# Performance work log

Hardware: AMD Instinct MI355X
Metric: run time of the kernel (lower is better)

## Reference

```python
"""Hybrid decoder layer with parallel head groups (Hymba-style integration).

One pre-norm residual layer: RMSNorm -> ONE combined input projection whose
columns are partitioned between two head groups that read the same normalised
input:
  group A: differential attention (8 heads, each two 64-d softmax maps whose
           difference, weighted by a learned lambda, mixes 128-d values;
           per-head RMSNorm and (1 - lambda_init) scaling), causal, ALiBi.
  group B: sliding-window (128) grouped-query attention (16 q heads, 4 kv
           heads) with learned per-head attention sinks, banded blocks, ALiBi.
The group outputs are concatenated (1024 + 1024 = 2048) into ONE output
projection and added to the residual. Then RMSNorm -> dense SwiGLU FFN ->
residual add. A final RMSNorm closes the trunk.

Inputs:  x (BATCH, SEQ, D_MODEL) float32 plus per-layer parameters.
Output:  (BATCH, SEQ, D_MODEL).
"""
import math
import jax, jax.numpy as jnp
from jax import lax
import numpy as np

D_MODEL = 2048
BATCH = 8
SEQ = 2048
DEPTH = 1

HEAD_DIM = 64
MIX_WIDTH = D_MODEL
DIFF_WIDTH = MIX_WIDTH // 2
DIFF_HEADS = DIFF_WIDTH // (2 * HEAD_DIM)
SWA_WIDTH = MIX_WIDTH - DIFF_WIDTH
SWA_Q_HEADS = SWA_WIDTH // HEAD_DIM
SWA_KV_HEADS = SWA_Q_HEADS // 4
SWA_GROUP = SWA_Q_HEADS // SWA_KV_HEADS
WINDOW = 128
Q_BLOCK = 128
D_FF = -(-8 * D_MODEL // (3 * 256)) * 256
RMS_EPS = 1e-5

DIFF_Q_COLS = DIFF_HEADS * 2 * HEAD_DIM
DIFF_K_COLS = DIFF_HEADS * 2 * HEAD_DIM
DIFF_V_COLS = DIFF_HEADS * 2 * HEAD_DIM
SWA_Q_COLS = SWA_Q_HEADS * HEAD_DIM
SWA_K_COLS = SWA_KV_HEADS * HEAD_DIM
SWA_V_COLS = SWA_KV_HEADS * HEAD_DIM
IN_COLS = DIFF_Q_COLS + DIFF_K_COLS + DIFF_V_COLS + SWA_Q_COLS + SWA_K_COLS + SWA_V_COLS


def alibi_slopes(n_heads):
    return np.array([2.0 ** (-8.0 * (h + 1) / n_heads) for h in range(n_heads)], dtype=np.float32)


def lambda_init_fn(layer_idx):
    return 0.8 - 0.6 * math.exp(-0.3 * layer_idx)


def rmsnorm(x, w):
    xf = x.astype(jnp.float32)
    y = xf * lax.rsqrt(jnp.mean(xf * xf, axis=-1, keepdims=True) + RMS_EPS)
    return (y * w.astype(jnp.float32)).astype(x.dtype)


def diff_attention(q, k, v, lq1, lk1, lq2, lk2, subln_w, lambda_init):
    B, S = q.shape[0], q.shape[1]
    nblk = S // Q_BLOCK
    lam = (jnp.exp(jnp.sum(lq1.astype(jnp.float32) * lk1.astype(jnp.float32)))
           - jnp.exp(jnp.sum(lq2.astype(jnp.float32) * lk2.astype(jnp.float32)))
           + lambda_init)
    slopes = jnp.asarray(alibi_slopes(DIFF_HEADS))
    scale = HEAD_DIM ** -0.5
    kpos = jnp.arange(S)
    qb = q.reshape(B, nblk, Q_BLOCK, DIFF_HEADS, 2, HEAD_DIM).transpose(1, 0, 2, 3, 4, 5)

    def one_block(args):
        qblk, n = args
        qpos = n * Q_BLOCK + jnp.arange(Q_BLOCK)
        s = jnp.einsum('bqhcd,bkhcd->bhcqk', qblk, k).astype(jnp.float32) * scale
        dist = (qpos[:, None] - kpos[None, :]).astype(jnp.float32)
        s = s - slopes[None, :, None, None, None] * dist
        s = jnp.where(dist >= 0, s, -jnp.inf)
        p = jax.nn.softmax(s, axis=-1)
        a = p[:, :, 0] - lam * p[:, :, 1]
        return jnp.einsum('bhqk,bkhe->bqhe', a.astype(v.dtype), v)

    o = lax.map(one_block, (qb, jnp.arange(nblk)))
    o = o.transpose(1, 0, 2, 3, 4).reshape(B, S, DIFF_HEADS, 2 * HEAD_DIM)
    o = rmsnorm(o, subln_w) * (1.0 - lambda_init)
    return o.reshape(B, S, DIFF_HEADS * 2 * HEAD_DIM)


def swa_sink_attention(q, k, v, sinks):
    B, S = q.shape[0], q.shape[1]
    nblk = S // WINDOW
    scale = HEAD_DIM ** -0.5
    qb = q.reshape(B, nblk, WINDOW, SWA_KV_HEADS, SWA_GROUP, HEAD_DIM)

    def band(t):
        tp = jnp.pad(t, ((0, 0), (WINDOW, 0), (0, 0), (0, 0)))
        tb = tp.reshape(B, nblk + 1, WINDOW, SWA_KV_HEADS, HEAD_DIM)
        return jnp.concatenate([tb[:, :-1], tb[:, 1:]], axis=2)

    kb, vb = band(k), band(v)
    s = jnp.einsum('bnqhgd,bnkhd->bnhgqk', qb, kb).astype(jnp.float32) * scale
    i = jnp.arange(WINDOW)[:, None]
    j = jnp.arange(2 * WINDOW)[None, :]
    dist = WINDOW + i - j
    blk = jnp.arange(nblk)[:, None, None]
    valid = (dist >= 0) & (dist < WINDOW) & (blk * WINDOW - WINDOW + j >= 0)
    slopes = jnp.asarray(alibi_slopes(SWA_Q_HEADS)).reshape(SWA_KV_HEADS, SWA_GROUP)
    s = s - slopes[:, :, None, None] * dist.astype(jnp.float32)
    s = jnp.where(valid[None, :, None, None], s, -jnp.inf)
    sink = jnp.broadcast_to(
        sinks.astype(jnp.float32).reshape(SWA_KV_HEADS, SWA_GROUP)[None, None, :, :, None, None],
        s.shape[:-1] + (1,))
    p = jax.nn.softmax(jnp.concatenate([s, sink], axis=-1), axis=-1)[..., :-1]
    o = jnp.einsum('bnhgqk,bnkhd->bnqhgd', p.astype(v.dtype), vb)
    return o.reshape(B, S, SWA_Q_HEADS * HEAD_DIM)


def setup_inputs(seed: int = 0) -> dict:
    key = jax.random.key(seed)
    ks = jax.random.split(key, 16)
    f32 = jnp.float32
    nrm = lambda k, shape, s: jax.random.normal(k, shape, f32) * s
    return {
        "x": nrm(ks[0], (BATCH, SEQ, D_MODEL), 1.0),
        "attn_norm_w": 1.0 + nrm(ks[1], (DEPTH, D_MODEL), 0.02),
        "w_in": nrm(ks[2], (DEPTH, D_MODEL, IN_COLS), D_MODEL ** -0.5),
        "lambda_q1": nrm(ks[3], (DEPTH, HEAD_DIM), 0.1),
        "lambda_k1": nrm(ks[4], (DEPTH, HEAD_DIM), 0.1),
        "lambda_q2": nrm(ks[5], (DEPTH, HEAD_DIM), 0.1),
        "lambda_k2": nrm(ks[6], (DEPTH, HEAD_DIM), 0.1),
        "subln_w": 1.0 + nrm(ks[7], (DEPTH, 2 * HEAD_DIM), 0.02),
        "sinks": nrm(ks[8], (DEPTH, SWA_Q_HEADS), 0.5),
        "w_out": nrm(ks[9], (DEPTH, MIX_WIDTH, D_MODEL), MIX_WIDTH ** -0.5),
        "ffn_norm_w": 1.0 + nrm(ks[10], (DEPTH, D_MODEL), 0.02),
        "w_gate": nrm(ks[11], (DEPTH, D_MODEL, D_FF), D_MODEL ** -0.5),
        "w_up": nrm(ks[12], (DEPTH, D_MODEL, D_FF), D_MODEL ** -0.5),
        "w_down": nrm(ks[13], (DEPTH, D_FF, D_MODEL), D_FF ** -0.5),
        "final_norm_w": 1.0 + nrm(ks[14], (D_MODEL,), 0.02),
    }


def reference(x, attn_norm_w, w_in, lambda_q1, lambda_k1, lambda_q2, lambda_k2, subln_w,
              sinks, w_out, ffn_norm_w, w_gate, w_up, w_down, final_norm_w):
    B, S = x.shape[0], x.shape[1]
    splits = np.cumsum([DIFF_Q_COLS, DIFF_K_COLS, DIFF_V_COLS, SWA_Q_COLS, SWA_K_COLS]).tolist()
    for l in range(DEPTH):
        lambda_init = lambda_init_fn(l)
        h = rmsnorm(x, attn_norm_w[l])
        proj = jnp.einsum('bsd,dc->bsc', h, w_in[l])
        qa, ka, va, qs, ksw, vs = jnp.split(proj, splits, axis=-1)
        oa = diff_attention(
            qa.reshape(B, S, DIFF_HEADS, 2, HEAD_DIM),
            ka.reshape(B, S, DIFF_HEADS, 2, HEAD_DIM),
            va.reshape(B, S, DIFF_HEADS, 2 * HEAD_DIM),
            lambda_q1[l], lambda_k1[l], lambda_q2[l], lambda_k2[l], subln_w[l], lambda_init)
        ob = swa_sink_attention(
            qs.reshape(B, S, SWA_Q_HEADS, HEAD_DIM),
            ksw.reshape(B, S, SWA_KV_HEADS, HEAD_DIM),
            vs.reshape(B, S, SWA_KV_HEADS, HEAD_DIM),
            sinks[l])
        mixed = jnp.concatenate([oa, ob], axis=-1)
        x = x + jnp.einsum('bsc,cd->bsd', mixed, w_out[l])
        h = rmsnorm(x, ffn_norm_w[l])
        g = jnp.einsum('bsd,df->bsf', h, w_gate[l])
        u = jnp.einsum('bsd,df->bsf', h, w_up[l])
        x = x + jnp.einsum('bsf,fd->bsd', jax.nn.silu(g) * u, w_down[l])
    return rmsnorm(x, final_norm_w)
```

## Files before the change

kernel.hip:

```cpp
#include <hip/hip_runtime.h>
#include <hip/hip_cooperative_groups.h>
#include <hip/hip_bf16.h>
#include <cstdio>
#include <cstdint>
#include <cmath>
namespace cg = cooperative_groups;
#define MK_N_LAUNCHES 1
namespace pg8 {
#define PG8_LAS __attribute__((address_space(3)))
typedef unsigned short bf16_t;
typedef short bf16x8 __attribute__((ext_vector_type(8)));
typedef float f32x4 __attribute__((ext_vector_type(4)));
typedef unsigned u32x4 __attribute__((ext_vector_type(4)));
constexpr int BM = 256, BK = 64, HALF = 128, HTB = HALF * BK * 2  , STAGE_BYTES = 8 * HTB, NXCD = 8, WGM = 8;

__host__ __device__ __forceinline__ int lds_byte(int r, int c) { const int st = (r >> 4) * 2 + (c >> 5), rr = r & 15, cc = c & 31, ob = rr * 64 + cc * 2; return st * 1024 + (ob ^ (((ob >> 9) & 1) << 5)); }
__host__ __device__ __forceinline__ void stage_rc(int b, int& R, int& C) { const int st = b / 1024, sb = b % 1024, swz = sb ^ (((sb >> 9) & 1) << 5); R = (st >> 1) * 16 + swz / 64; C = (st & 1) * 32 + (swz % 64) / 2; }
__host__ __device__ __forceinline__ int perm32(int rho) { const int n = rho >> 4, i = rho & 15; return 8 * (i >> 2) + 4 * n + (i & 3); }

struct Unit { int pm, pn; };
struct Gemm { const bf16_t* A; const bf16_t* Bt; int M, N, K; };

struct StaticOrder {
    int nM, nN, nwg, G, c;
// ... 89 lines not shown
#define PG8_LDB(dst, b, h) do { _Pragma("unroll") for (int n = 0; n < 2; ++n) _Pragma("unroll") for (int k = 0; k < 2; ++k) dst[n][k] = *(const PG8_LAS bf16x8*)(lds + PG8_SB(b, h) + boff + n * 2048 + k * 1024); } while (0)
#define PG8_MMA(ai, bj, At, Bt) do { __builtin_amdgcn_s_setprio(1); _Pragma("unroll") for (int m = 0; m < 4; ++m) _Pragma("unroll") for (int n = 0; n < 2; ++n) _Pragma("unroll") for (int k = 0; k < 2; ++k) \
        acc[ai][bj][m][n] = __builtin_amdgcn_mfma_f32_16x16x32_bf16(Bt[n][k], At[m][k], acc[ai][bj][m][n], 0, 0, 0); __builtin_amdgcn_s_setprio(0); } while (0)
#define PG8_WAIT_V(n) asm volatile("s_waitcnt vmcnt(" #n ")" ::: "memory")
#define PG8_WAIT_L(n) asm volatile("s_waitcnt lgkmcnt(" #n ")" ::: "memory")
#define PG8_BAR __builtin_amdgcn_s_barrier()
#define PG8_SCHED __builtin_amdgcn_sched_barrier(0)
    Unit cur, nxt; int ui = 0;
    if (!S.next(0, cur)) return;
    f32x4 acc[2][2][4][2];
#pragma unroll
    for (int a = 0; a < 2; ++a)
#pragma unroll
        for (int b = 0; b < 2; ++b)
#pragma unroll
            for (int m = 0; m < 4; ++m)
#pragma unroll
                for (int n = 0; n < 2; ++n) acc[a][b][m][n] = (f32x4){0.f, 0.f, 0.f, 0.f};
    bf16x8 At[4][2], B0[2][2], B1[2][2];
    const char* cA = (const char*)g.A + (size_t)cur.pm * tstep; const char* cB = (const char*)g.Bt + (size_t)cur.pn * tstep;
    S.a_ready(cur);
    if constexpr (SP2) {
        PG8_STAGE(PG8_SB(0, 0), cB, voffB); PG8_STAGE(PG8_SB(0, 1), cB + hstep, voffB); PG8_STAGE(PG8_SA(0, 0), cA, voffA); PG8_STAGE(PG8_SA(0, 1), cA + hstep, voffA);
        if (wr == 1) PG8_BAR;
        PG8_WAIT_V(2); PG8_BAR;
        PG8_STAGE(PG8_SB(1, 0), cB + kstep, voffB); PG8_STAGE(PG8_SA(1, 0), cA + kstep, voffA); PG8_STAGE(PG8_SB(1, 1), cB + hstep + kstep, voffB);
        PG8_WAIT_V(6); PG8_BAR;
    } else {
        PG8_STAGE(PG8_SB(0, 0), cB, voffB); PG8_STAGE(PG8_SA(0, 0), cA, voffA); PG8_STAGE(PG8_SB(0, 1), cB + hstep, voffB); PG8_STAGE(PG8_SA(0, 1), cA + hstep, voffA);
        if (wr == 1) PG8_BAR;
        PG8_WAIT_V(4); PG8_BAR;
        PG8_STAGE(PG8_SB(1, 0), cB + kstep, voffB); PG8_STAGE(PG8_SA(1, 0), cA + kstep, voffA); PG8_STAGE(PG8_SB(1, 1), cB + hstep + kstep, voffB);
        PG8_WAIT_V(6); PG8_BAR;
    }
    for (;;) {
        const bool has_next = S.next(ui + 1, nxt);
        const char* nA = has_next ? (const char*)g.A + (size_t)nxt.pm * tstep : cA; const char* nB = has_next ? (const char*)g.Bt + (size_t)nxt.pn * tstep : cB;
        for (int t = 0; t < nt; t += 2) {
            const bool last = (t == nt - 2);
            const char* a1 = cA + (size_t)(t + 1) * kstep;
            const char* a2 = last ? nA : cA + (size_t)(t + 2) * kstep; const char* b2 = last ? nB : cB + (size_t)(t + 2) * kstep;
            const char* a3 = a2 + kstep; const char* b3 = b2 + kstep;
            if (last && has_next) S.a_ready(nxt);
            if constexpr (SP2) {
            PG8_LDB(B0, 0, 0); PG8_LDB(B1, 0, 1); PG8_SCHED; PG8_LDA(At, 0, 0); PG8_STAGE(PG8_SA(1, 1), a1 + hstep, voffA);
            PG8_WAIT_V(8); PG8_WAIT_L(0); PG8_BAR; PG8_MMA(0, 0, At, B0); PG8_MMA(0, 1, At, B1); PG8_BAR; PG8_SCHED;
            PG8_LDA(At, 0, 1); PG8_STAGE(PG8_SB(0, 0), b2, voffB); PG8_STAGE(PG8_SB(0, 1), b2 + hstep, voffB); PG8_STAGE(PG8_SA(0, 0), a2, voffA);
            PG8_WAIT_V(8); PG8_WAIT_L(0); PG8_BAR; PG8_MMA(1, 0, At, B0); PG8_MMA(1, 1, At, B1); PG8_BAR; PG8_SCHED;
            PG8_LDB(B0, 1, 0); PG8_LDB(B1, 1, 1); PG8_SCHED; PG8_LDA(At, 1, 0); PG8_STAGE(PG8_SA(0, 1), a2 + hstep, voffA);
            PG8_WAIT_V(8); PG8_WAIT_L(0); PG8_BAR; PG8_MMA(0, 0, At, B0); PG8_MMA(0, 1, At, B1); PG8_BAR; PG8_SCHED;
            PG8_LDA(At, 1, 1); PG8_STAGE(PG8_SB(1, 0), b3, voffB); PG8_STAGE(PG8_SB(1, 1), b3 + hstep, voffB); PG8_STAGE(PG8_SA(1, 0), a3, voffA);
            PG8_WAIT_V(8); PG8_WAIT_L(0); PG8_BAR; PG8_MMA(1, 0, At, B0); PG8_MMA(1, 1, At, B1); PG8_BAR; PG8_SCHED;
            } else {
            PG8_LDB(B0, 0, 0); PG8_SCHED; PG8_LDA(At, 0, 0); PG8_STAGE(PG8_SA(1, 1), a1 + hstep, voffA);
            PG8_WAIT_L(8); PG8_BAR; PG8_WAIT_L(0); PG8_MMA(0, 0, At, B0); PG8_BAR; PG8_SCHED;
            PG8_LDB(B1, 0, 1); PG8_STAGE(PG8_SB(0, 0), b2, voffB);
            PG8_BAR; PG8_WAIT_L(0); PG8_MMA(0, 1, At, B1); PG8_BAR;
            PG8_LDA(At, 0, 1); PG8_STAGE(PG8_SA(0, 0), a2, voffA);
            PG8_BAR; PG8_WAIT_L(0); PG8_MMA(1, 0, At, B0); PG8_BAR; PG8_SCHED;
            PG8_STAGE(PG8_SB(0, 1), b2 + hstep, voffB);
            PG8_WAIT_V(6); PG8_BAR; PG8_MMA(1, 1, At, B1); PG8_BAR;
            PG8_LDB(B0, 1, 0); PG8_SCHED; PG8_LDA(At, 1, 0); PG8_STAGE(PG8_SA(0, 1), a2 + hstep, voffA);
            PG8_WAIT_L(8); PG8_BAR; PG8_WAIT_L(0); PG8_MMA(0, 0, At, B0); PG8_BAR; PG8_SCHED;
            PG8_LDB(B1, 1, 1); PG8_STAGE(PG8_SB(1, 0), b3, voffB);
            PG8_BAR; PG8_WAIT_L(0); PG8_MMA(0, 1, At, B1); PG8_BAR;
            PG8_LDA(At, 1, 1); PG8_STAGE(PG8_SA(1, 0), a3, voffA);
            PG8_BAR; PG8_WAIT_L(0); PG8_MMA(1, 0, At, B0); PG8_BAR; PG8_SCHED;
            PG8_STAGE(PG8_SB(1, 1), b3 + hstep, voffB);
            PG8_WAIT_V(6); PG8_BAR; PG8_MMA(1, 1, At, B1); PG8_BAR;
            }
        }
        if constexpr (ALIGN_EPI) { if (wr == 0) PG8_BAR; }
        if constexpr (!Epi::AFTER_DRAIN) { E(acc, cur, wr, wc, fr, fq); S.done(cur); }
        if (!has_next) break;
#pragma unroll
        for (int a = 0; a < 2; ++a)
#pragma unroll
            for (int b = 0; b < 2; ++b)
#pragma unroll
                for (int m = 0; m < 4; ++m)
#pragma unroll
                    for (int n = 0; n < 2; ++n) acc[a][b][m][n] = (f32x4){0.f, 0.f, 0.f, 0.f};
        cur = nxt; cA = nA; cB = nB; ++ui;
        if constexpr (ALIGN_EPI) { if (wr == 1) PG8_BAR; }
    }
    PG8_WAIT_V(0);
    if constexpr (!ALIGN_EPI) { if (wr == 0) PG8_BAR; }
    PG8_BAR;
    if constexpr (Epi::AFTER_DRAIN) { E.fused(acc, cur, wr, wc, fr, fq, lds, wid, lane); S.done(cur); }
#undef PG8_SA
#undef PG8_SB
#undef PG8_STAGE
#undef PG8_LDA
#undef PG8_LDB
#undef PG8_MMA
#undef PG8_WAIT_V
#undef PG8_WAIT_L
#undef PG8_BAR
#undef PG8_SCHED
}
}
namespace att {
#define ATT_LAS __attribute__((address_space(3)))
typedef unsigned short bf16_t;
typedef short bf16x8 __attribute__((ext_vector_type(8)));
typedef short s16x4 __attribute__((ext_vector_type(4)));
typedef float f32x16 __attribute__((ext_vector_type(16)));
typedef float f32x4 __attribute__((ext_vector_type(4)));
typedef unsigned u32x4 __attribute__((ext_vector_type(4)));
typedef unsigned u32x2 __attribute__((ext_vector_type(2)));
constexpr int SEQ = 2048, PITCH = 4608, OPITCH = 2048;
__device__ __forceinline__ unsigned cvtpk(float lo, float hi) { typedef float f2_t __attribute__((ext_vector_type(2))); typedef __bf16 b2_t __attribute__((ext_vector_type(2))); f2_t v = {lo, hi}; b2_t b = __builtin_convertvector(v, b2_t); return __builtin_bit_cast(unsigned, b); }
__device__ __forceinline__ float swapmax(float m) { auto rr = __builtin_amdgcn_permlane32_swap(__float_as_uint(m), __float_as_uint(m), false, false); return fmaxf(__uint_as_float(rr[0]), __uint_as_float(rr[1])); }
__device__ __forceinline__ float swapsum(float m) { auto rr = __builtin_amdgcn_permlane32_swap(__float_as_uint(m), __float_as_uint(m), false, false); return __uint_as_float(rr[0]) + __uint_as_float(rr[1]); }
__device__ __forceinline__ s16x4 vtr(ATT_LAS const char* p) { return __builtin_bit_cast(s16x4, __builtin_amdgcn_ds_read_tr16_b64_v4i16((ATT_LAS s16x4*)p)); }

struct UnitP {
    int b, q0;
    int qcol, kcol, vcol;
    int kofs;
    float slope2;
    float m_init, l_init;
    int T0, T1;
    int tlo, thi;
    int window;
    int maskall;
    int ocol;
};

template <int DV, int KW>
__device__ __forceinline__ void attn_unit(ATT_LAS char* lds, const bf16_t* __restrict__ P, bf16_t* __restrict__ MIX, const UnitP up, bool diff, float lam, const float* __restrict__ subln_w, int tid) {
    static_assert(KW == DV && (KW == 128 || KW == 64), "tile geometry");
    constexpr int ROWB = KW * 2, CPR = ROWB / 16, RPP = 1024 / ROWB, NP = 64 / RPP / 8, TILEB = 64 * ROWB, STG = 2 * TILEB, NSTG = 4, NEB = DV / 32, NI = 2 * NP;
    constexpr bool WIDE = (KW == 128);
    const int lane = tid & 63, wid = __builtin_amdgcn_readfirstlane(tid >> 6), r32 = lane & 31, hi = lane >> 5, wq = wid & 3, g = wid >> 2;
    const int qw = up.q0 + 32 * wq, q = qw + r32;
    const size_t rowbase = (size_t)up.b * SEQ;
    __syncthreads();
    unsigned kso[NP], vso[NP];
#pragma unroll
    for (int i = 0; i < NP; ++i) { const int piece = wid + 8 * i, row = RPP * piece + lane / CPR, slot = lane % CPR;
        const int kch = WIDE ? (slot ^ (row & 15)) : (slot ^ ((row >> 1) & 7));
        const int vch = ((((slot >> 2) ^ (WIDE ? (row & 3) : ((row >> 1) & 1))) << 2) | (slot & 3));
        kso[i] = (unsigned)(row * PITCH + up.kcol + kch * 8); vso[i] = (unsigned)(row * PITCH + up.vcol + vch * 8); }
    const bf16_t* Pb = P + rowbase * PITCH;
#define ATT_DMA(t, sg) do { const bf16_t* tb_ = Pb + (size_t)(t) * 64 * PITCH; \
    _Pragma("unroll") for (int i_ = 0; i_ < NP; ++i_) { \
        __builtin_amdgcn_global_load_lds((const unsigned*)(tb_ + kso[i_]), (ATT_LAS unsigned*)(lds + (sg) * STG + (wid + 8 * i_) * 1024), 16, 0, 0); \
        __builtin_amdgcn_global_load_lds((const unsigned*)(tb_ + vso[i_]), (ATT_LAS unsigned*)(lds + (sg) * STG + TILEB + (wid + 8 * i_) * 1024), 16, 0, 0); } } while (0)
    bf16x8 qr[4];
    { const bf16_t* qp = P + (rowbase + q) * PITCH + up.qcol + hi * 8;
#pragma unroll
      for (int d0 = 0; d0 < 4; ++d0) qr[d0] = *(const bf16x8*)(qp + d0 * 16); }
#pragma unroll
    for (int j = 0; j < 2; ++j) if (up.T0 + j <= up.T1) ATT_DMA(up.T0 + j, j);
    f32x16 o[NEB];
#pragma unroll
    for (int e = 0; e < NEB; ++e)
#pragma unroll
        for (int r = 0; r < 16; ++r) o[e][r] = 0.f;
    float mhat = up.l_init != 0.f ? up.m_init + up.slope2 * (float)q : 0.f, l = hi == 0 ? up.l_init : 0.f;
    float cb[16];
#pragma unroll
    for (int r = 0; r < 16; ++r) cb[r] = up.slope2 * (float)((r & 3) + 8 * (r >> 2));
    int kad[4];
#pragma unroll
    for (int d0 = 0; d0 < 4; ++d0) { const int c = (up.kofs >> 4) + 2 * d0 + hi; kad[d0] = r32 * ROWB + ((WIDE ? (c ^ (r32 & 15)) : (c ^ ((r32 >> 1) & 7))) << 4); }
    const int i16 = lane & 15, q4 = i16 >> 2, vsw = WIDE ? q4 : (q4 >> 1);
    const int vlane = TILEB + (4 * hi + q4) * ROWB + 32 * ((lane >> 4) & 1) + 8 * (i16 & 3);
    int vad[NEB];
#pragma unroll
    for (int e = 0; e < NEB; ++e) vad[e] = vlane + ((e ^ vsw) << 6);
    bf16x8 pa[4];
#define ATT_PV(sgi) do { ATT_LAS const char* Sv_ = lds + (sgi) * STG; \
    _Pragma("unroll") for (int e = 0; e < NEB; ++e) _Pragma("unroll") for (int ks = 0; ks < 4; ++ks) { \
        const s16x4 lo = vtr(Sv_ + vad[e] + ks * 16 * ROWB), hh = vtr(Sv_ + vad[e] + ks * 16 * ROWB + 8 * ROWB); \
        const bf16x8 vf = {lo[0], lo[1], lo[2], lo[3], hh[0], hh[1], hh[2], hh[3]}; \
        o[e] = __builtin_amdgcn_mfma_f32_32x32x16_bf16(vf, pa[ks], o[e], 0, 0, 0); } } while (0)
    for (int t = up.T0; t <= up.T1 + 1; ++t) {
        const int sg = (t - up.T0) & (NSTG - 1);
        if (t + 1 <= up.T1) { if (NI == 4) asm volatile("s_waitcnt vmcnt(4) lgkmcnt(0)" ::: "memory"); else asm volatile("s_waitcnt vmcnt(2) lgkmcnt(0)" ::: "memory"); }
        else asm volatile("s_waitcnt vmcnt(0) lgkmcnt(0)" ::: "memory");
        __builtin_amdgcn_s_barrier();
        asm volatile("" ::: "memory");
        if (t + 2 <= up.T1) ATT_DMA(t + 2, (sg + 2) & (NSTG - 1));
        if (g == 1 && t - 1 >= up.tlo && t - 1 <= up.thi && t - 1 >= up.T0) ATT_PV((sg + NSTG - 1) & (NSTG - 1));
        if (t >= up.tlo && t <= up.thi && t <= up.T1) {
            ATT_LAS const char* Sb = lds + sg * STG;
            f32x16 p0, p1;
            { const float base0 = up.slope2 * (float)(64 * t + 4 * hi) - mhat, base1 = base0 + 32.f * up.slope2;
#pragma unroll
              for (int r = 0; r < 16; ++r) { p0[r] = cb[r] + base0; p1[r] = cb[r] + base1; } }
#pragma unroll
            for (int d0 = 0; d0 < 4; ++d0) {
                const bf16x8 k0 = *(ATT_LAS const bf16x8*)(Sb + kad[d0]), k1 = *(ATT_LAS const bf16x8*)(Sb + kad[d0] + 32 * ROWB);
                p0 = __builtin_amdgcn_mfma_f32_32x32x16_bf16(k0, qr[d0], p0, 0, 0, 0);
                p1 = __builtin_amdgcn_mfma_f32_32x32x16_bf16(k1, qr[d0], p1, 0, 0, 0);
            }
            if (up.maskall || t == up.thi) {
                const int kvb = 64 * t + 4 * hi, qlo = q - up.window;
#pragma unroll
                for (int r = 0; r < 16; ++r) { const int kv = kvb + (r & 3) + 8 * (r >> 2);
                    if (kv > q || kv <= qlo) p0[r] = -INFINITY;
                    if (kv + 32 > q || kv + 32 <= qlo) p1[r] = -INFINITY; }
            }
            float ra = fmaxf(fmaxf(p0[0], p0[1]), p1[0]), rb = fmaxf(fmaxf(p0[2], p0[3]), p1[1]); ra = fmaxf(fmaxf(ra, p1[2]), p1[3]);
#pragma unroll
            for (int r = 4; r < 16; r += 4) { ra = fmaxf(fmaxf(ra, p0[r]), p0[r + 1]); rb = fmaxf(fmaxf(rb, p0[r + 2]), p0[r + 3]); ra = fmaxf(fmaxf(ra, p1[r]), p1[r + 1]); rb = fmaxf(fmaxf(rb, p1[r + 2]), p1[r + 3]); }
            const float rm = swapmax(fmaxf(ra, rb));
            if (__any(rm > 8.f)) {
                const float dl = fmaxf(rm, 0.f), alpha = __builtin_amdgcn_exp2f(-dl);
                mhat += dl; l *= alpha;
#pragma unroll
                for (int r = 0; r < 16; ++r) { p0[r] -= dl; p1[r] -= dl; }
#pragma unroll
                for (int e = 0; e < NEB; ++e)
#pragma unroll
                    for (int r = 0; r < 16; ++r) o[e][r] *= alpha;
            }
            float ps = 0.f;
#pragma unroll
            for (int r = 0; r < 16; ++r) { p0[r] = __builtin_amdgcn_exp2f(p0[r]); p1[r] = __builtin_amdgcn_exp2f(p1[r]); ps += p0[r] + p1[r]; }
            l += ps;
#pragma unroll
            for (int s = 0; s < 2; ++s) {
                u32x4 w0, w1;
                w0.x = cvtpk(p0[8 * s + 0], p0[8 * s + 1]); w0.y = cvtpk(p0[8 * s + 2], p0[8 * s + 3]); w0.z = cvtpk(p0[8 * s + 4], p0[8 * s + 5]); w0.w = cvtpk(p0[8 * s + 6], p0[8 * s + 7]);
                w1.x = cvtpk(p1[8 * s + 0], p1[8 * s + 1]); w1.y = cvtpk(p1[8 * s + 2], p1[8 * s + 3]); w1.z = cvtpk(p1[8 * s + 4], p1[8 * s + 5]); w1.w = cvtpk(p1[8 * s + 6], p1[8 * s + 7]);
                pa[s] = __builtin_bit_cast(bf16x8, w0); pa[2 + s] = __builtin_bit_cast(bf16x8, w1);
            }
            if (g == 0) ATT_PV(sg);
        }
    }
#undef ATT_PV
#undef ATT_DMA
    asm volatile("s_waitcnt vmcnt(0) lgkmcnt(0)" ::: "memory");
    __builtin_amdgcn_s_barrier();
    asm volatile("" ::: "memory");
    const float lt = swapsum(l), inv = 1.f / lt;
    if (!diff) {
        bf16_t* op = MIX + (rowbase + q) * OPITCH + up.ocol + 4 * hi;
#pragma unroll
        for (int e = 0; e < NEB; ++e)
#pragma unroll
            for (int r4 = 0; r4 < 4; ++r4) { u32x2 w; w.x = cvtpk(o[e][4 * r4] * inv, o[e][4 * r4 + 1] * inv); w.y = cvtpk(o[e][4 * r4 + 2] * inv, o[e][4 * r4 + 3] * inv);
                *(u32x2*)(op + e * 32 + 8 * r4) = w; }
    } else {
        ATT_LAS float* xb = (ATT_LAS float*)(lds + wq * (NEB * 16 * 64 * 4)) + lane;
        if (g == 1) { const float sc = lam * inv;
#pragma unroll
            for (int e = 0; e < NEB; ++e)
#pragma unroll
                for (int r = 0; r < 16; ++r) xb[(e * 16 + r) * 64] = o[e][r] * sc; }
        __syncthreads();
        if (g == 0) { float ss = 0.f;
#pragma unroll
            for (int e = 0; e < NEB; ++e)
#pragma unroll
                for (int r = 0; r < 16; ++r) { const float d = o[e][r] * inv - xb[(e * 16 + r) * 64]; o[e][r] = d; ss += d * d; }
            ss = swapsum(ss);
            const float rs = rsqrtf(ss * (1.f / DV) + 1e-5f) * 0.8f;
            bf16_t* op = MIX + (rowbase + q) * OPITCH + up.ocol + 4 * hi;
#pragma unroll
            for (int e = 0; e < NEB; ++e)
#pragma unroll
                for (int r4 = 0; r4 < 4; ++r4) { const f32x4 wv = *(const f32x4*)(subln_w + e * 32 + 8 * r4 + 4 * hi);
                    u32x2 w; w.x = cvtpk(o[e][4 * r4] * rs * wv[0], o[e][4 * r4 + 1] * rs * wv[1]); w.y = cvtpk(o[e][4 * r4 + 2] * rs * wv[2], o[e][4 * r4 + 3] * rs * wv[3]);
                    *(u32x2*)(op + e * 32 + 8 * r4) = w; } }
    }
}
}
constexpr int NWAVES = 8;
#ifndef MK_N_LAUNCHES
#define MK_N_LAUNCHES 1
#endif
constexpr int N_PHASES = 7;
constexpr int BATCH = 8, SEQ = 2048, D = 2048, M = BATCH * SEQ, INC = 4608, DFF = 5632, NGU = 2 * DFF;
constexpr float RMS_EPS = 1e-5f;
constexpr float QSCALE2 = 0.125f * 1.4426950408889634f;
constexpr size_t MiB = 1u << 20;
constexpr size_t WS_PART1 = 1 * MiB, WS_PART2 = 3 * MiB;
constexpr size_t WS_WIN = 8 * MiB, WS_WOUT = 26 * MiB, WS_WGU = 34 * MiB, WS_WDN = 78 * MiB;
constexpr size_t WS_XN = 100 * MiB;
constexpr size_t WS_PROJ = 164 * MiB, WS_MIX = 308 * MiB;
constexpr size_t WS_H = 164 * MiB;
constexpr size_t WS_END = 372 * MiB;
static_assert(WS_H + (size_t)M * DFF * 2 <= WS_END && WS_MIX + (size_t)M * D * 2 <= WS_END && WS_PROJ + (size_t)M * INC * 2 <= WS_MIX, "ws map");
constexpr int RING_BYTES = 131072, LDS_BYTES = 147456;

#define LAS __attribute__((address_space(3)))
typedef unsigned short bf16;
typedef unsigned v4u __attribute__((ext_vector_type(4)));
typedef float f32x4 __attribute__((ext_vector_type(4)));
__device__ __forceinline__ unsigned pk2(float lo, float hi) { return pg8::cvt_pk_bf16(lo, hi); }
__device__ __forceinline__ float wave_sum(float v) {
#pragma unroll
    for (int o = 1; o < 64; o <<= 1) v += __shfl_xor(v, o);
    return v;
}
__device__ __forceinline__ void transpose_item(const float* __restrict__ W, int K, int N, bf16* __restrict__ WT, int dst_row0, const float* __restrict__ kscale, float cscale, LAS float* scr, int k0, int n0, int lane) {
    f32x4 v[16];
    const float* src = W + (size_t)(k0 + (lane >> 4)) * N + n0 + 4 * (lane & 15);
#pragma unroll
    for (int i = 0; i < 16; ++i) v[i] = __builtin_nontemporal_load((const f32x4*)(src + (size_t)(4 * i) * N));
#pragma unroll
    for (int i = 0; i < 16; ++i) { const int kk = 4 * i + (lane >> 4); float sc = cscale; if (kscale) sc *= kscale[k0 + kk];
        LAS float* d = scr + kk * 65 + 4 * (lane & 15); d[0] = v[i].x * sc; d[1] = v[i].y * sc; d[2] = v[i].z * sc; d[3] = v[i].w * sc; }
    asm volatile("s_waitcnt lgkmcnt(0)" ::: "memory");
    const int c = lane & 7;
#pragma unroll
    for (int j = 0; j < 8; ++j) { const int n = (lane >> 3) + 8 * j; const LAS float* s = scr + (8 * c) * 65 + n;
        v4u o; o.x = pk2(s[0 * 65], s[1 * 65]); o.y = pk2(s[2 * 65], s[3 * 65]); o.z = pk2(s[4 * 65], s[5 * 65]); o.w = pk2(s[6 * 65], s[7 * 65]);
        *(v4u*)(WT + (size_t)(dst_row0 + n) * K + k0 + 8 * c) = o; }
    asm volatile("s_waitcnt lgkmcnt(0)" ::: "memory");
}

struct TwiceOrder { pg8::StaticOrder S; __device__ bool next(int i, pg8::Unit& u) const { return S.next(i >> 1, u); } __device__ __forceinline__ void a_ready(const pg8::Unit&) const {} __device__ __forceinline__ void done(const pg8::Unit&) const {} };
struct Args { const float* in[15]; float* out; unsigned char* ws; int ph_lo, ph_hi; };
enum { I_X = 0, I_ANW, I_WIN, I_LQ1, I_LK1, I_LQ2, I_LK2, I_SUBLN, I_SINKS, I_WOUT, I_FNW, I_WG, I_WU, I_WD, I_FINW };

#ifndef CV_SPLIT
#define CV_SPLIT 0
#endif
constexpr int CV_IN = (D / 64) * (INC / 64), CV_OUT = (D / 64) * (D / 64), CV_G = (D / 64) * (DFF / 64), CV_DN = (DFF / 64) * (D / 64), CV_ALL = CV_IN + CV_OUT + 2 * CV_G + CV_DN, CV_P0_LAST = CV_SPLIT ? CV_IN : CV_ALL;
__device__ __forceinline__ void convert_weights(const Args& args, unsigned char* ws, LAS float* scr, int first, int last, int widx, int nw, int lane) {
    bf16* Win_t = (bf16*)(ws + WS_WIN); bf16* Wout_t = (bf16*)(ws + WS_WOUT); bf16* Wgu_t = (bf16*)(ws + WS_WGU); bf16* Wdn_t = (bf16*)(ws + WS_WDN);
    for (int it = first + widx; it < last; it += nw) {
        int r = it;
        if (r < CV_IN) { const int nblk = INC / 64, k0 = 64 * (r / nblk), n0 = 64 * (r % nblk); const float cs = (n0 < 1024 || (n0 >= 3072 && n0 < 4096)) ? QSCALE2 : 1.f;
            transpose_item(args.in[I_WIN], D, INC, Win_t, n0, nullptr, cs, scr, k0, n0, lane); continue; } r -= CV_IN;
        if (r < CV_OUT) { const int nblk = D / 64, k0 = 64 * (r / nblk), n0 = 64 * (r % nblk); transpose_item(args.in[I_WOUT], D, D, Wout_t, n0, nullptr, 1.f, scr, k0, n0, lane); continue; } r -= CV_OUT;
        if (r < 2 * CV_G) { const int up = r >= CV_G; if (up) r -= CV_G; const int nblk = DFF / 64, k0 = 64 * (r / nblk), n0 = 64 * (r % nblk);
            transpose_item(args.in[up ? I_WU : I_WG], D, DFF, Wgu_t, 256 * (n0 / 128) + 128 * up + (n0 % 128), args.in[I_FNW], 1.f, scr, k0, n0, lane); continue; } r -= 2 * CV_G;
        { const int nblk = D / 64, k0 = 64 * (r / nblk), n0 = 64 * (r % nblk); transpose_item(args.in[I_WD], DFF, D, Wdn_t, n0, nullptr, 1.f, scr, k0, n0, lane); }
    }
}

__global__ void __launch_bounds__(NWAVES * 64, 2) hymba_fwd(Args args) {
    extern __shared__ __attribute__((aligned(16))) unsigned char lds_raw[];
    cg::grid_group grid = cg::this_grid();
    LAS unsigned char* lds = (LAS unsigned char*)lds_raw;
    const int tid = threadIdx.x, lane = tid & 63, wave = __builtin_amdgcn_readfirstlane(tid >> 6);
    const int G = gridDim.x, bx = blockIdx.x, vcu = (G % 8 == 0) ? (bx % 8) * (G / 8) + bx / 8 : bx;
    unsigned char* ws = args.ws;
    const float* x = args.in[I_X]; float* out = args.out;
    bf16* Win_t = (bf16*)(ws + WS_WIN); bf16* Wout_t = (bf16*)(ws + WS_WOUT); bf16* Wgu_t = (bf16*)(ws + WS_WGU); bf16* Wdn_t = (bf16*)(ws + WS_WDN);
    bf16* XN = (bf16*)(ws + WS_XN); bf16* PROJ = (bf16*)(ws + WS_PROJ); bf16* MIX = (bf16*)(ws + WS_MIX); bf16* HB = (bf16*)(ws + WS_H);
    float* part1 = (float*)(ws + WS_PART1); float* part2 = (float*)(ws + WS_PART2);
    const int lo = args.ph_lo, hi = args.ph_hi;
#define IN(k) (lo <= (k) && (k) < hi)
#define SEAM(k) do { if (IN(k) && IN((k) + 1)) grid.sync(); } while (0)
#ifndef PROBE_PHASE
#define PROBE_PHASE -1
#endif
#define REP(k) for (int rep_ = 0; rep_ < ((PROBE_PHASE == (k)) ? 2 : 1); ++rep_, ((PROBE_PHASE == (k)) && rep_ < 2 ? (grid.sync(), 0) : 0))

    REP(0) if (IN(0)) {
        LAS float* scr = (LAS float*)(lds + wave * 16640);
        const int gw = vcu * NWAVES + wave, NGW = G * NWAVES;
#if defined(P0_TOUCH) && P0_TOUCH
        {
            const int widx[5] = {I_WIN, I_WOUT, I_WG, I_WU, I_WD}; const size_t wn4[5] = {(size_t)D * INC / 4, (size_t)D * D / 4, (size_t)D * DFF / 4, (size_t)D * DFF / 4, (size_t)DFF * D / 4};
            f32x4 acc4 = {0.f, 0.f, 0.f, 0.f};
#pragma unroll
            for (int w = 0; w < 5; ++w) { const f32x4* src = (const f32x4*)args.in[widx[w]];
                for (size_t i = (size_t)gw * 64 + lane; i < wn4[w]; i += (size_t)NGW * 64 * 4) {
                    f32x4 a = src[i], b = (i + (size_t)NGW * 64 < wn4[w]) ? src[i + (size_t)NGW * 64] : acc4, c = (i + (size_t)NGW * 128 < wn4[w]) ? src[i + (size_t)NGW * 128] : acc4, d = (i + (size_t)NGW * 192 < wn4[w]) ? src[i + (size_t)NGW * 192] : acc4;
                    acc4 = acc4 + a + b + c + d; } }
            if (acc4.x + acc4.y + acc4.z + acc4.w == 1.2345e38f) ((float*)(ws + WS_PART2))[gw * 64 + lane] = acc4.x;
        }
#endif
        convert_weights(args, ws, scr, 0, CV_P0_LAST, gw, NGW, lane);
        const f32x4* wn = (const f32x4*)args.in[I_ANW] + lane;
        for (int rp_ = 0; rp_ < (PROBE_PHASE == 11 ? 2 : 1); ++rp_)
        for (int m = gw; m < M; m += NGW) {
            const f32x4* xr = (const f32x4*)(x + (size_t)m * D) + lane;
            f32x4 v[8]; float s = 0.f;
#pragma unroll
            for (int j = 0; j < 8; ++j) { v[j] = xr[64 * j]; s += (v[j].x * v[j].x + v[j].y * v[j].y) + (v[j].z * v[j].z + v[j].w * v[j].w); }
            const float rstd = rsqrtf(wave_sum(s) * (1.f / D) + RMS_EPS);
            unsigned long long* o8 = (unsigned long long*)(XN + (size_t)m * D) + lane;
#pragma unroll
            for (int j = 0; j < 8; ++j) { const f32x4 w = wn[64 * j]; o8[64 * j] = (unsigned long long)pk2(v[j].x * rstd * w.x, v[j].y * rstd * w.y) | ((unsigned long long)pk2(v[j].z * rstd * w.z, v[j].w * rstd * w.w) << 32); }
        }
        __syncthreads();
    }
    SEAM(0);
    REP(1) if (IN(1)) {
        pg8::Gemm g{XN, Win_t, M, INC, D}; pg8::StaticOrder S; S.init(M, INC, G, bx);
        pg8::EpiStore E{PROJ, INC};
#if PROBE_PHASE == 21
        { TwiceOrder S2{S}; pg8::gemm_phase<pg8::EpiStore, TwiceOrder, true, true>(lds, g, S2, E); }
#else
        pg8::gemm_phase<pg8::EpiStore, pg8::StaticOrder, true, true>(lds, g, S, E);
#endif
        { const int nwg = (M / 256) * (INC / 256), maxU = (nwg + G - 1) / G; int nIdle = G * maxU - nwg, idx = bx - (G - nIdle); if (nIdle == 0) { nIdle = G; idx = bx; }
          if (idx >= 0 && CV_P0_LAST < CV_ALL) convert_weights(args, ws, (LAS float*)(lds + wave * 16640), CV_P0_LAST, CV_ALL, idx * NWAVES + wave, nIdle * NWAVES, lane); }
        __syncthreads();
    }
    SEAM(1);
    REP(2) if (IN(2)) {
        const float* lq1 = args.in[I_LQ1]; const float* lk1 = args.in[I_LK1]; const float* lq2 = args.in[I_LQ2]; const float* lk2 = args.in[I_LK2];
        const float s1 = wave_sum(lq1[lane] * lk1[lane]), s2 = wave_sum(lq2[lane] * lk2[lane]);
        const float lam = expf(s1) - expf(s2) + 0.2f;
        const int wq = wave & 3, gsel = wave >> 2;
        for (int i = vcu; i < 512; i += G) {
            const int bh = i >> 3, xq = i & 7, b = bh >> 3, h = bh & 7;
#pragma unroll 1
            for (int k = 0; k < 2; ++k) {
                const int qblk = k ? 15 - xq : xq;
                att::UnitP up; up.b = b; up.q0 = 128 * qblk; up.qcol = h * 128 + gsel * 64; up.kcol = 1024 + h * 128; up.vcol = 2048 + h * 128; up.kofs = gsel * 128;
                up.slope2 = exp2f(-(float)(h + 1)) * 1.4426950408889634f; up.m_init = -1e30f; up.l_init = 0.f;
                up.T0 = 0; up.T1 = 2 * qblk + 1; up.tlo = 0; up.thi = (up.q0 + 32 * wq) >> 6; up.window = 1 << 20; up.maskall = 0; up.ocol = h * 128;
                att::attn_unit<128, 128>((LAS char*)lds, PROJ, MIX, up, true, lam, args.in[I_SUBLN], tid);
            }
        }
        for (int i = vcu; i < 1024; i += G) {
            const int qblk = i & 15, pair = (i >> 4) & 1, hkv = (i >> 5) & 3, b = i >> 7, hq = hkv * 4 + pair * 2 + gsel, a = 2 * qblk;
            att::UnitP up; up.b = b; up.q0 = 128 * qblk; up.qcol = 3072 + hq * 64; up.kcol = 4096 + hkv * 64; up.vcol = 4352 + hkv * 64; up.kofs = 0;
            up.slope2 = exp2f(-0.5f * (float)(hq + 1)) * 1.4426950408889634f; up.m_init = args.in[I_SINKS][hq] * 1.4426950408889634f; up.l_init = 1.f;
            up.T0 = a - 2 < 0 ? 0 : a - 2; up.T1 = a + 1; up.tlo = a - 2 + (wq >> 1); up.thi = a + (wq >> 1); up.window = 128; up.maskall = 1; up.ocol = 1024 + hq * 64;
            att::attn_unit<64, 64>((LAS char*)lds, PROJ, MIX, up, false, 0.f, nullptr, tid);
        }
        __syncthreads();
    }
    SEAM(2);
    REP(3) if (IN(3)) {
        pg8::Gemm g{MIX, Wout_t, M, D, D}; pg8::StaticOrder S; S.init(M, D, G, bx);
        pg8::EpiResid<false> E{x, XN, part1, D};
        pg8::gemm_phase<pg8::EpiResid<false>, pg8::StaticOrder, true, true>(lds, g, S, E);
    }
    SEAM(3);
    REP(4) if (IN(4)) {
        pg8::Gemm g{XN, Wgu_t, M, NGU, D}; pg8::StaticOrder S; S.init(M, NGU, G, bx);
        pg8::EpiSwiGLU E{HB, DFF, part1, 1.f / D, RMS_EPS};
#if PROBE_PHASE == 24
        { TwiceOrder S2{S}; pg8::gemm_phase<pg8::EpiSwiGLU, TwiceOrder, true, true>(lds, g, S2, E); }
#else
        pg8::gemm_phase<pg8::EpiSwiGLU, pg8::StaticOrder, true, true>(lds, g, S, E);
#endif
    }
    SEAM(4);
    REP(5) if (IN(5)) {
        pg8::Gemm g{HB, Wdn_t, M, D, DFF}; pg8::StaticOrder S; S.init(M, D, G, bx);
        pg8::EpiResid<true> E{XN, XN, part2, D};
        pg8::gemm_phase<pg8::EpiResid<true>, pg8::StaticOrder, true, true>(lds, g, S, E);
    }
    SEAM(5);
    REP(6) if (IN(6)) {
        const int gw = vcu * NWAVES + wave, NGW = G * NWAVES;
        const f32x4* wn = (const f32x4*)args.in[I_FINW] + 2 * lane;
        for (int m = gw; m < M; m += NGW) {
            const float s = wave_sum(lane < 32 ? part2[(size_t)m * 32 + lane] : 0.f);
            const float rstd = rsqrtf(s * (1.f / D) + RMS_EPS);
            const v4u* xr = (const v4u*)(XN + (size_t)m * D) + lane; f32x4* orow = (f32x4*)(out + (size_t)m * D) + 2 * lane;
#pragma unroll
            for (int j = 0; j < 4; ++j) { const v4u w = xr[64 * j]; const f32x4 w0 = wn[128 * j], w1 = wn[128 * j + 1];
                const f32x4 a = {__uint_as_float(w.x << 16), __uint_as_float(w.x & 0xffff0000u), __uint_as_float(w.y << 16), __uint_as_float(w.y & 0xffff0000u)};
                const f32x4 b = {__uint_as_float(w.z << 16), __uint_as_float(w.z & 0xffff0000u), __uint_as_float(w.w << 16), __uint_as_float(w.w & 0xffff0000u)};
                __builtin_nontemporal_store(a * rstd * w0, orow + 128 * j); __builtin_nontemporal_store(b * rstd * w1, orow + 128 * j + 1); }
        }
    }
#undef IN
#undef SEAM
}

extern "C" void kernel_launch(void* const* d_in, const int* in_sizes, int n_in, void* d_out, int out_size, void* d_ws, size_t ws_size, hipStream_t stream) {
    static int grid = 0;
    if (grid == 0) {
        if (n_in != 15 || out_size != M * D || ws_size < WS_END) { fprintf(stderr, "kernel_launch: unexpected shapes (n_in %d out %d ws %zu)\n", n_in, out_size, ws_size); grid = -1; return; }
        int dev = 0, cus = 0, per_cu = 0;
        hipGetDevice(&dev); hipDeviceGetAttribute(&cus, hipDeviceAttributeMultiprocessorCount, dev);
        if (hipFuncSetAttribute((const void*)hymba_fwd, hipFuncAttributeMaxDynamicSharedMemorySize, LDS_BYTES) != hipSuccess) { fprintf(stderr, "kernel_launch: hipFuncSetAttribute failed\n"); grid = -1; return; }
        if (hipOccupancyMaxActiveBlocksPerMultiprocessor(&per_cu, (const void*)hymba_fwd, NWAVES * 64, LDS_BYTES) != hipSuccess || per_cu < 1) { fprintf(stderr, "kernel_launch: occupancy query says %d\n", per_cu); per_cu = 1; }
        (void)hipGetLastError();
        grid = cus * 1;
        fprintf(stderr, "kernel_launch: grid %d (cus %d, per_cu %d)\n", grid, cus, per_cu);
    }
    if (grid < 0) return;
    Args a{};
    for (int i = 0; i < 15; ++i) a.in[i] = (const float*)d_in[i];
    a.out = (float*)d_out; a.ws = (unsigned char*)d_ws;
#if MK_N_LAUNCHES == 1
    a.ph_lo = 0; a.ph_hi = N_PHASES;
    void* kargs[] = {&a};
    hipError_t e = hipLaunchCooperativeKernel((const void*)hymba_fwd, dim3(grid), dim3(NWAVES * 64), kargs, LDS_BYTES, stream);
    if (e != hipSuccess) fprintf(stderr, "kernel_launch: cooperative launch failed: %s\n", hipGetErrorString(e));
#else
    for (int p = 0; p < N_PHASES; ++p) { a.ph_lo = p; a.ph_hi = p + 1; hipLaunchKernelGGL(hymba_fwd, dim3(grid), dim3(NWAVES * 64), LDS_BYTES, stream, a); }
#endif
}
```

Before: 1.739 ms.

## Replace cooperative grid.sync with hierarchical per-XCD atomic barrier

Replaces the cooperative-groups grid.sync at phase seams with a custom two-level barrier. Blocks first synchronise within their XCD through per-XCD counters, then one leader per XCD synchronises through a top-level counter, with a spin timeout as a safety valve. The workspace head is zeroed with a memset before each launch. It also switches weight-conversion loads from nontemporal to normal and reorders conversion items into k/n tiles for locality. Risks: the extra memset launch, spin overhead, and a correctness dependence on the barrier counters overlapping the start of the workspace.

```diff
diff --git a/kernel.hip b/kernel.hip
--- a/kernel.hip
+++ b/kernel.hip
@@ -415,7 +415,7 @@
     f32x4 v[16];
     const float* src = W + (size_t)(k0 + (lane >> 4)) * N + n0 + 4 * (lane & 15);
 #pragma unroll
-    for (int i = 0; i < 16; ++i) v[i] = __builtin_nontemporal_load((const f32x4*)(src + (size_t)(4 * i) * N));
+    for (int i = 0; i < 16; ++i) v[i] = *(const f32x4*)(src + (size_t)(4 * i) * N);
 #pragma unroll
     for (int i = 0; i < 16; ++i) { const int kk = 4 * i + (lane >> 4); float sc = cscale; if (kscale) sc *= kscale[k0 + kk];
         LAS float* d = scr + kk * 65 + 4 * (lane & 15); d[0] = v[i].x * sc; d[1] = v[i].y * sc; d[2] = v[i].z * sc; d[3] = v[i].w * sc; }
@@ -428,24 +428,93 @@
     asm volatile("s_waitcnt lgkmcnt(0)" ::: "memory");
 }
 
+#define XB_TMO      128
+#define XB_XCNT(j)  (256  + 64 * (j))
+#define XB_XSUB(j)  (1280 + 64 * (j))
+#define XB_XGEN(j)  (2304 + 64 * (j))
+#define XB_TOP      3328
+#define XB_TOPGEN   3392
+#define XCD_BAR_WORDS 3456
+#define XB_SPIN_CAP (1u << 18)
+
+__device__ __forceinline__ unsigned xb_ld(unsigned* p)              { return __hip_atomic_load(p, __ATOMIC_RELAXED, __HIP_MEMORY_SCOPE_AGENT); }
+__device__ __forceinline__ unsigned xb_add(unsigned* p, unsigned v) { return __hip_atomic_fetch_add(p, v, __ATOMIC_RELAXED, __HIP_MEMORY_SCOPE_AGENT); }
+__device__ __forceinline__ unsigned xb_xcc_id() { return (unsigned)__builtin_amdgcn_s_getreg((3 << 11) | 20) & 0xFu; }
+#define XB_SPIN(cond, bar) do { unsigned _sp = 0; while (cond) { __builtin_amdgcn_s_sleep(1); \
+    if ((++_sp & 255u) == 0u) { if (xb_ld(&(bar)[XB_TMO])) break; if (_sp > XB_SPIN_CAP) { atomicAdd(&(bar)[XB_TMO], 1u); break; } } } } while (0)
+
+struct XcdBarrier {
+    unsigned* bar; unsigned x;
+    volatile LAS unsigned* st;
+};
+
+__device__ __forceinline__ XcdBarrier xcd_barrier_post(unsigned* bar, volatile LAS unsigned* st) {
+    XcdBarrier b; b.bar = bar; b.x = xb_xcc_id(); b.st = st;
+    if (threadIdx.x == 0) (void)xb_add(&bar[XB_XCNT(b.x)], 1u);
+    return b;
+}
+__device__ __forceinline__ void xcd_barrier_complete(unsigned* bar, unsigned x, unsigned& nloc, unsigned& nx) {
+    const unsigned G = gridDim.x * gridDim.y * gridDim.z;
+    unsigned sum, cnt, mine, sp = 0u;
+    for (;;) {
+        sum = 0u; cnt = 0u; mine = 0u;
+#pragma unroll
+        for (unsigned j = 0; j < 16; ++j) { const unsigned c = xb_ld(&bar[XB_XCNT(j)]); sum += c; cnt += (c > 0u) ? 1u : 0u; mine = (j == x) ? c : mine; }
+        if (sum == G) break;
+        __builtin_amdgcn_s_sleep(1);
+        if ((++sp & 255u) == 0u) { if (xb_ld(&bar[XB_TMO])) break; if (sp > XB_SPIN_CAP) { atomicAdd(&bar[XB_TMO], 1u); break; } }
+    }
+    nloc = mine > 0u ? mine : 1u; nx = cnt > 0u ? cnt : 1u;
+}
+
+__device__ __forceinline__ void xcd_barrier(const XcdBarrier& b) {
+    asm volatile("s_waitcnt vmcnt(0)" ::: "memory");
+    __syncthreads();
+    if (threadIdx.x == 0) {
+        unsigned* bar = b.bar;
+        __builtin_amdgcn_s_waitcnt(0);
+        unsigned nloc = b.st[0], nx = b.st[1];
+        if (nloc == 0u) { xcd_barrier_complete(bar, b.x, nloc, nx); b.st[0] = nloc; b.st[1] = nx; }
+        const unsigned old = xb_add(&bar[XB_XSUB(b.x)], 1u);
+        const unsigned gen = old / nloc;
+        if (old + 1u == (gen + 1u) * nloc) {
+            __builtin_amdgcn_fence(__ATOMIC_RELEASE, "agent");
+            asm volatile("s_waitcnt vmcnt(0)" ::: "memory");
+            const unsigned og = xb_add(&bar[XB_TOP], 1u);
+            const unsigned tg = og / nx;
+            if (og + 1u == (tg + 1u) * nx) xb_add(&bar[XB_TOPGEN], 1u);
+            else XB_SPIN(xb_ld(&bar[XB_TOPGEN]) == tg, bar);
+            __builtin_amdgcn_fence(__ATOMIC_ACQUIRE, "agent");
+            xb_add(&bar[XB_XGEN(b.x)], 1u);
+            asm volatile("s_waitcnt vmcnt(0)" ::: "memory");
+        } else {
+            XB_SPIN(xb_ld(&bar[XB_XGEN(b.x)]) == gen, bar);
+            __builtin_amdgcn_fence(__ATOMIC_ACQUIRE, "agent");
+            asm volatile("s_waitcnt vmcnt(0)" ::: "memory");
+        }
+    }
+    __syncthreads();
+}
+
 struct TwiceOrder { pg8::StaticOrder S; __device__ bool next(int i, pg8::Unit& u) const { return S.next(i >> 1, u); } __device__ __forceinline__ void a_ready(const pg8::Unit&) const {} __device__ __forceinline__ void done(const pg8::Unit&) const {} };
 struct Args { const float* in[15]; float* out; unsigned char* ws; int ph_lo, ph_hi; };
 enum { I_X = 0, I_ANW, I_WIN, I_LQ1, I_LK1, I_LQ2, I_LK2, I_SUBLN, I_SINKS, I_WOUT, I_FNW, I_WG, I_WU, I_WD, I_FINW };
 
+__device__ __forceinline__ void item_kn(int r, int nblk_n, int& k0, int& n0) { const int g8 = r >> 3, w = r & 7, hn = nblk_n >> 1; n0 = 64 * (2 * (g8 % hn) + (w & 1)); k0 = 64 * (4 * (g8 / hn) + (w >> 1)); }
 #ifndef CV_SPLIT
 #define CV_SPLIT 0
 #endif
-constexpr int CV_IN = (D / 64) * (INC / 64), CV_OUT = (D / 64) * (D / 64), CV_G = (D / 64) * (DFF / 64), CV_DN = (DFF / 64) * (D / 64), CV_ALL = CV_IN + CV_OUT + 2 * CV_G + CV_DN, CV_P0_LAST = CV_SPLIT ? CV_IN : CV_ALL;
-__device__ __forceinline__ void convert_weights(const Args& args, unsigned char* ws, LAS float* scr, int first, int last, int widx, int nw, int lane) {
+constexpr int CV_IN = (D / 64) * (INC / 64), CV_OUT = (D / 64) * (D / 64), CV_G = (D / 64) * (DFF / 64), CV_DN = (DFF / 64) * (D / 64), CV_ALL = CV_IN + CV_OUT + 2 * CV_G + CV_DN, CV_T0 = CV_IN + CV_OUT, CV_T1 = CV_T0 + CV_G;
+__device__ __forceinline__ void convert_weights(const Args& args, unsigned char* ws, LAS float* scr, int first, int last, int skip0, int skip1, int widx, int nw, int lane) {
     bf16* Win_t = (bf16*)(ws + WS_WIN); bf16* Wout_t = (bf16*)(ws + WS_WOUT); bf16* Wgu_t = (bf16*)(ws + WS_WGU); bf16* Wdn_t = (bf16*)(ws + WS_WDN);
-    for (int it = first + widx; it < last; it += nw) {
-        int r = it;
-        if (r < CV_IN) { const int nblk = INC / 64, k0 = 64 * (r / nblk), n0 = 64 * (r % nblk); const float cs = (n0 < 1024 || (n0 >= 3072 && n0 < 4096)) ? QSCALE2 : 1.f;
+    for (int it = first + widx; it < last - (skip1 - skip0); it += nw) {
+        int r = it; if (r >= skip0) r += skip1 - skip0;
+        if (r < CV_IN) { int k0, n0; item_kn(r, INC / 64, k0, n0); const float cs = (n0 < 1024 || (n0 >= 3072 && n0 < 4096)) ? QSCALE2 : 1.f;
             transpose_item(args.in[I_WIN], D, INC, Win_t, n0, nullptr, cs, scr, k0, n0, lane); continue; } r -= CV_IN;
-        if (r < CV_OUT) { const int nblk = D / 64, k0 = 64 * (r / nblk), n0 = 64 * (r % nblk); transpose_item(args.in[I_WOUT], D, D, Wout_t, n0, nullptr, 1.f, scr, k0, n0, lane); continue; } r -= CV_OUT;
-        if (r < 2 * CV_G) { const int up = r >= CV_G; if (up) r -= CV_G; const int nblk = DFF / 64, k0 = 64 * (r / nblk), n0 = 64 * (r % nblk);
+        if (r < CV_OUT) { int k0, n0; item_kn(r, D / 64, k0, n0); transpose_item(args.in[I_WOUT], D, D, Wout_t, n0, nullptr, 1.f, scr, k0, n0, lane); continue; } r -= CV_OUT;
+        if (r < 2 * CV_G) { const int up = r >= CV_G; if (up) r -= CV_G; int k0, n0; item_kn(r, DFF / 64, k0, n0);
             transpose_item(args.in[up ? I_WU : I_WG], D, DFF, Wgu_t, 256 * (n0 / 128) + 128 * up + (n0 % 128), args.in[I_FNW], 1.f, scr, k0, n0, lane); continue; } r -= 2 * CV_G;
-        { const int nblk = D / 64, k0 = 64 * (r / nblk), n0 = 64 * (r % nblk); transpose_item(args.in[I_WD], DFF, D, Wdn_t, n0, nullptr, 1.f, scr, k0, n0, lane); }
+        { int k0, n0; item_kn(r, D / 64, k0, n0); transpose_item(args.in[I_WD], DFF, D, Wdn_t, n0, nullptr, 1.f, scr, k0, n0, lane); }
     }
 }
 
@@ -461,12 +530,21 @@
     bf16* XN = (bf16*)(ws + WS_XN); bf16* PROJ = (bf16*)(ws + WS_PROJ); bf16* MIX = (bf16*)(ws + WS_MIX); bf16* HB = (bf16*)(ws + WS_H);
     float* part1 = (float*)(ws + WS_PART1); float* part2 = (float*)(ws + WS_PART2);
     const int lo = args.ph_lo, hi = args.ph_hi;
+    volatile LAS unsigned* bst = (volatile LAS unsigned*)(lds + LDS_BYTES - 64);
+    if (tid < 2) bst[tid] = 0u;
+    __syncthreads();
+    XcdBarrier gbar; gbar.bar = (unsigned*)ws; gbar.x = 0; gbar.st = bst;
+    if (hi - lo > 1) gbar = xcd_barrier_post((unsigned*)ws, bst);
+    if (hi > 1000) grid.sync();
 #define IN(k) (lo <= (k) && (k) < hi)
-#define SEAM(k) do { if (IN(k) && IN((k) + 1)) grid.sync(); } while (0)
+#ifndef SYNC_REPEAT
+#define SYNC_REPEAT 1
+#endif
+#define SEAM(k) do { if (IN(k) && IN((k) + 1)) { for (int sr_ = 0; sr_ < SYNC_REPEAT; ++sr_) xcd_barrier(gbar); } } while (0)
 #ifndef PROBE_PHASE
 #define PROBE_PHASE -1
 #endif
-#define REP(k) for (int rep_ = 0; rep_ < ((PROBE_PHASE == (k)) ? 2 : 1); ++rep_, ((PROBE_PHASE == (k)) && rep_ < 2 ? (grid.sync(), 0) : 0))
+#define REP(k) for (int rep_ = 0; rep_ < ((PROBE_PHASE == (k)) ? 2 : 1); ++rep_, ((PROBE_PHASE == (k)) && rep_ < 2 ? (xcd_barrier(gbar), 0) : 0))
 
     REP(0) if (IN(0)) {
         LAS float* scr = (LAS float*)(lds + wave * 16640);
@@ -483,7 +561,7 @@
             if (acc4.x + acc4.y + acc4.z + acc4.w == 1.2345e38f) ((float*)(ws + WS_PART2))[gw * 64 + lane] = acc4.x;
         }
 #endif
-        convert_weights(args, ws, scr, 0, CV_P0_LAST, gw, NGW, lane);
+        convert_weights(args, ws, scr, 0, CV_ALL, CV_SPLIT ? CV_T0 : 0, CV_SPLIT ? CV_T1 : 0, gw, NGW, lane);
         const f32x4* wn = (const f32x4*)args.in[I_ANW] + lane;
         for (int rp_ = 0; rp_ < (PROBE_PHASE == 11 ? 2 : 1); ++rp_)
         for (int m = gw; m < M; m += NGW) {
@@ -508,7 +586,7 @@
         pg8::gemm_phase<pg8::EpiStore, pg8::StaticOrder, true, true>(lds, g, S, E);
 #endif
         { const int nwg = (M / 256) * (INC / 256), maxU = (nwg + G - 1) / G; int nIdle = G * maxU - nwg, idx = bx - (G - nIdle); if (nIdle == 0) { nIdle = G; idx = bx; }
-          if (idx >= 0 && CV_P0_LAST < CV_ALL) convert_weights(args, ws, (LAS float*)(lds + wave * 16640), CV_P0_LAST, CV_ALL, idx * NWAVES + wave, nIdle * NWAVES, lane); }
+          if (idx >= 0 && CV_SPLIT) convert_weights(args, ws, (LAS float*)(lds + wave * 16640), CV_T0, CV_T1, 0, 0, idx * NWAVES + wave, nIdle * NWAVES, lane); }
         __syncthreads();
     }
     SEAM(1);
@@ -591,6 +669,7 @@
         fprintf(stderr, "kernel_launch: grid %d (cus %d, per_cu %d)\n", grid, cus, per_cu);
     }
     if (grid < 0) return;
+    if (hipMemsetAsync(d_ws, 0, 16384, stream) != hipSuccess) { fprintf(stderr, "kernel_launch: memset failed\n"); return; }
     Args a{};
     for (int i = 0; i < 15; ++i) a.in[i] = (const float*)d_in[i];
     a.out = (float*)d_out; a.ws = (unsigned char*)d_ws;
```

Result: faster. 1.612 ms (-7.3%).
